# Kernel optimization log

Hardware: AMD Instinct MI355X
Metric: run time of the kernel (lower is better)

Reference implementation:

```python
import math
import jax, jax.numpy as jnp
from jax import lax

D_MODEL = 2048
BATCH = 2
SEQ = 8192
DEPTH = 4
DEC_BATCH = 32
DEC_SEQ = 64
PAST_LEN = 1024

D_SSM = D_MODEL // 2
D_ATT = D_MODEL // 2
D_INNER = D_SSM + D_ATT
SSM_GROUP = 16
N_GROUPS = D_SSM // SSM_GROUP
STATE_DIM = 64
HEAD_DIM = 128
N_HEADS = D_ATT // HEAD_DIM
Q_BLOCK = 128
D_PROJ = 2 * D_SSM + 4 * D_ATT + N_HEADS
EPS = 1e-6
F_BIAS_INIT = 3.0
DT_MIN = 0.001
DT_MAX = 0.1


def _rmsnorm(x, g):
    xf = x.astype(jnp.float32)
    y = xf * lax.rsqrt(jnp.mean(xf * xf, axis=-1, keepdims=True) + EPS)
    return (y * g.astype(jnp.float32)).astype(x.dtype)


def _s5_scan(u, log_dt, a_re, a_im, b_re, b_im, c_re, c_im, d, h0_re, h0_im):
    f32 = jnp.float32
    bsz, L, _ = u.shape
    uf = u.astype(f32).reshape(bsz, L, N_GROUPS, SSM_GROUP)
    dt = jnp.exp(log_dt.astype(f32))[:, None]
    ar = a_re.astype(f32)
    ai = a_im.astype(f32)
    mag = jnp.exp(ar * dt)
    abar_re = mag * jnp.cos(ai * dt)
    abar_im = mag * jnp.sin(ai * dt)
    den = ar * ar + ai * ai
    nr = abar_re - 1.0
    ni = abar_im
    coef_re = (nr * ar + ni * ai) / den
    coef_im = (ni * ar - nr * ai) / den
    bu_re = jnp.einsum('blgc,gpc->blgp', uf, b_re.astype(f32))
    bu_im = jnp.einsum('blgc,gpc->blgp', uf, b_im.astype(f32))
    bb_re = coef_re * bu_re - coef_im * bu_im
    bb_im = coef_re * bu_im + coef_im * bu_re
    if h0_re is not None:
        h0r = h0_re.astype(f32)
        h0i = h0_im.astype(f32)
        bb_re = bb_re.at[:, 0].add(abar_re * h0r - abar_im * h0i)
        bb_im = bb_im.at[:, 0].add(abar_re * h0i + abar_im * h0r)
    a_re_t = jnp.broadcast_to(abar_re, bb_re.shape)
    a_im_t = jnp.broadcast_to(abar_im, bb_im.shape)

    def combine(e1, e2):
        a1r, a1i, b1r, b1i = e1
        a2r, a2i, b2r, b2i = e2
        return (a2r * a1r - a2i * a1i,
                a2r * a1i + a2i * a1r,
                a2r * b1r - a2i * b1i + b2r,
                a2r * b1i + a2i * b1r + b2i)

    _, _, h_re, h_im = lax.associative_scan(combine, (a_re_t, a_im_t, bb_re, bb_im), axis=1)
    y = (jnp.einsum('blgp,gcp->blgc', h_re, c_re.astype(f32))
         - jnp.einsum('blgp,gcp->blgc', h_im, c_im.astype(f32))
         + d.astype(f32) * uf)
    return y.reshape(bsz, L, D_SSM), h_re[:, -1], h_im[:, -1]


def _fox_block(q, cq, qpos, k, v, ck, kpos):
    s = jnp.einsum('bqhd,bkhd->bhqk', q, k).astype(jnp.float32) * (HEAD_DIM ** -0.5)
    s = s + (jnp.transpose(cq, (0, 2, 1))[..., :, None] - jnp.transpose(ck, (0, 2, 1))[..., None, :])
    mask = kpos[None, :] <= qpos[:, None]
    s = jnp.where(mask, s, -jnp.inf)
    p = jax.nn.softmax(s, axis=-1)
    return jnp.einsum('bhqk,bkhd->bqhd', p.astype(v.dtype), v)


def _layer(x, params, past):
    (g, w_in, b_f, qg, kg, log_dt, a_re, a_im, b_re, b_im, c_re, c_im, d,
     w_glu, b_glu, ssm_ng, att_ng, w_out) = params
    bsz, L, _ = x.shape
    h = _rmsnorm(x, g)
    proj = h @ w_in
    splits = [D_SSM, 2 * D_SSM, 2 * D_SSM + D_ATT, 2 * D_SSM + 2 * D_ATT,
              2 * D_SSM + 3 * D_ATT, 2 * D_SSM + 4 * D_ATT]
    u, z_ssm, q, k, v, z_att, f_pre = jnp.split(proj, splits, axis=-1)

    if past is None:
        h0_re, h0_im = None, None
    else:
        h0_re, h0_im = past[3], past[4]
    y_ssm, hT_re, hT_im = _s5_scan(u, log_dt, a_re, a_im, b_re, b_im, c_re, c_im, d, h0_re, h0_im)
    zs = jax.nn.gelu(y_ssm, approximate=False)
    y_ssm = zs * jax.nn.sigmoid(zs @ w_glu.astype(jnp.float32) + b_glu.astype(jnp.float32))
    y_ssm = y_ssm * jax.nn.silu(z_ssm.astype(jnp.float32))
    y_ssm = _rmsnorm(y_ssm, ssm_ng).astype(x.dtype)

    q = _rmsnorm(q.reshape(bsz, L, N_HEADS, HEAD_DIM), qg)
    k = _rmsnorm(k.reshape(bsz, L, N_HEADS, HEAD_DIM), kg)
    v = v.reshape(bsz, L, N_HEADS, HEAD_DIM)
    logf = jax.nn.log_sigmoid(f_pre.astype(jnp.float32) + b_f.astype(jnp.float32))
    if past is None:
        k_all, v_all, logf_all = k, v, logf
        offset = 0
    else:
        k_past, v_past, logf_past = past[0], past[1], past[2]
        k_all = jnp.concatenate([k_past, k.astype(k_past.dtype)], axis=1)
        v_all = jnp.concatenate([v_past, v.astype(v_past.dtype)], axis=1)
        logf_all = jnp.concatenate([logf_past.astype(jnp.float32), logf], axis=1)
        offset = k_past.shape[1]
    c_all = jnp.cumsum(logf_all, axis=1)
    cq = c_all[:, offset:]
    S = k_all.shape[1]
    kpos = jnp.arange(S, dtype=jnp.int32)
    qpos = offset + jnp.arange(L, dtype=jnp.int32)
    q = q.astype(k_all.dtype)
    if L <= Q_BLOCK:
        o = _fox_block(q, cq, qpos, k_all, v_all, c_all, kpos)
    else:
        nblk = L // Q_BLOCK
        qb = jnp.transpose(q.reshape(bsz, nblk, Q_BLOCK, N_HEADS, HEAD_DIM), (1, 0, 2, 3, 4))
        cqb = jnp.transpose(cq.reshape(bsz, nblk, Q_BLOCK, N_HEADS), (1, 0, 2, 3))
        qposb = qpos.reshape(nblk, Q_BLOCK)
        ob = lax.map(lambda a: _fox_block(a[0], a[1], a[2], k_all, v_all, c_all, kpos), (qb, cqb, qposb))
        o = jnp.transpose(ob, (1, 0, 2, 3, 4))
    o = o.reshape(bsz, L, D_ATT).astype(jnp.float32)
    y_att = _rmsnorm(o * jax.nn.silu(z_att.astype(jnp.float32)), att_ng).astype(x.dtype)

    y = jnp.concatenate([y_ssm, y_att], axis=-1)
    x = x + (y @ w_out).astype(x.dtype)
    return x, (k, v, logf, hT_re, hT_im)


def setup_inputs(seed: int = 0) -> dict:
    key = jax.random.key(seed)
    ks = jax.random.split(key, 32)
    f32 = jnp.float32
    nrm = lambda k, shape, scale: jax.random.normal(k, shape, f32) * scale
    x_prompt = nrm(ks[0], (BATCH, SEQ, D_MODEL), 1.0)
    x_sample = nrm(ks[1], (DEC_BATCH, DEC_SEQ, D_MODEL), 1.0)
    cache_k = nrm(ks[2], (DEPTH, DEC_BATCH, PAST_LEN, N_HEADS, HEAD_DIM), 1.0)
    cache_v = nrm(ks[3], (DEPTH, DEC_BATCH, PAST_LEN, N_HEADS, HEAD_DIM), 1.0)
    cache_logf = jax.nn.log_sigmoid(F_BIAS_INIT + nrm(ks[4], (DEPTH, DEC_BATCH, PAST_LEN, N_HEADS), 1.0))
    state_ssm_re = nrm(ks[5], (DEPTH, DEC_BATCH, N_GROUPS, STATE_DIM), 0.1)
    state_ssm_im = nrm(ks[6], (DEPTH, DEC_BATCH, N_GROUPS, STATE_DIM), 0.1)
    norm_gain = 1.0 + nrm(ks[7], (DEPTH, D_MODEL), 0.01)
    w_in = nrm(ks[8], (DEPTH, D_MODEL, D_PROJ), D_MODEL ** -0.5)
    b_f = F_BIAS_INIT + nrm(ks[9], (DEPTH, N_HEADS), 0.1)
    q_norm_gain = 1.0 + nrm(ks[10], (DEPTH, HEAD_DIM), 0.01)
    k_norm_gain = 1.0 + nrm(ks[11], (DEPTH, HEAD_DIM), 0.01)
    ssm_log_dt = jax.random.uniform(ks[12], (DEPTH, N_GROUPS), f32, math.log(DT_MIN), math.log(DT_MAX))
    n_idx = jnp.arange(STATE_DIM, dtype=f32)
    ssm_a_re = -0.5 + nrm(ks[13], (DEPTH, N_GROUPS, STATE_DIM), 0.01)
    ssm_a_im = math.pi * n_idx + nrm(ks[14], (DEPTH, N_GROUPS, STATE_DIM), 0.01)
    ssm_b_re = nrm(ks[15], (DEPTH, N_GROUPS, STATE_DIM, SSM_GROUP), (2 * SSM_GROUP) ** -0.5)
    ssm_b_im = nrm(ks[16], (DEPTH, N_GROUPS, STATE_DIM, SSM_GROUP), (2 * SSM_GROUP) ** -0.5)
    ssm_c_re = nrm(ks[17], (DEPTH, N_GROUPS, SSM_GROUP, STATE_DIM), STATE_DIM ** -0.5)
    ssm_c_im = nrm(ks[18], (DEPTH, N_GROUPS, SSM_GROUP, STATE_DIM), STATE_DIM ** -0.5)
    ssm_d = nrm(ks[19], (DEPTH, N_GROUPS, SSM_GROUP), 1.0)
    w_glu = nrm(ks[20], (DEPTH, D_SSM, D_SSM), D_SSM ** -0.5)
    b_glu = nrm(ks[21], (DEPTH, D_SSM), 0.01)
    ssm_out_norm = 1.0 + nrm(ks[22], (DEPTH, D_SSM), 0.01)
    att_out_norm = 1.0 + nrm(ks[23], (DEPTH, D_ATT), 0.01)
    w_out = nrm(ks[24], (DEPTH, D_INNER, D_MODEL), 0.5 * D_INNER ** -0.5)
    return {"x_prompt": x_prompt, "x_sample": x_sample,
            "cache_k": cache_k, "cache_v": cache_v, "cache_logf": cache_logf,
            "state_ssm_re": state_ssm_re, "state_ssm_im": state_ssm_im,
            "norm_gain": norm_gain, "w_in": w_in, "b_f": b_f,
            "q_norm_gain": q_norm_gain, "k_norm_gain": k_norm_gain,
            "ssm_log_dt": ssm_log_dt, "ssm_a_re": ssm_a_re, "ssm_a_im": ssm_a_im,
            "ssm_b_re": ssm_b_re, "ssm_b_im": ssm_b_im, "ssm_c_re": ssm_c_re, "ssm_c_im": ssm_c_im,
            "ssm_d": ssm_d, "w_glu": w_glu, "b_glu": b_glu,
            "ssm_out_norm": ssm_out_norm, "att_out_norm": att_out_norm, "w_out": w_out}


def reference(x_prompt, x_sample, cache_k, cache_v, cache_logf, state_ssm_re, state_ssm_im,
              norm_gain, w_in, b_f, q_norm_gain, k_norm_gain, ssm_log_dt, ssm_a_re, ssm_a_im,
              ssm_b_re, ssm_b_im, ssm_c_re, ssm_c_im, ssm_d, w_glu, b_glu,
              ssm_out_norm, att_out_norm, w_out):
    xp, xs = x_prompt, x_sample
    kp_l, vp_l, fp_l, hrp_l, hip_l = [], [], [], [], []
    ks_l, vs_l, fs_l, hrs_l, his_l = [], [], [], [], []
    for l in range(DEPTH):
        params = (norm_gain[l], w_in[l], b_f[l], q_norm_gain[l], k_norm_gain[l], ssm_log_dt[l],
                  ssm_a_re[l], ssm_a_im[l], ssm_b_re[l], ssm_b_im[l], ssm_c_re[l], ssm_c_im[l],
                  ssm_d[l], w_glu[l], b_glu[l], ssm_out_norm[l], att_out_norm[l], w_out[l])
        xp, (kp, vp, fp, hrp, hip) = _layer(xp, params, None)
        xs, (kk, vv, ff, hrs, his) = _layer(
            xs, params, (cache_k[l], cache_v[l], cache_logf[l], state_ssm_re[l], state_ssm_im[l]))
        kp_l.append(kp); vp_l.append(vp); fp_l.append(fp); hrp_l.append(hrp); hip_l.append(hip)
        ks_l.append(kk); vs_l.append(vv); fs_l.append(ff); hrs_l.append(hrs); his_l.append(his)
    return (xp, xs,
            jnp.stack(kp_l), jnp.stack(vp_l), jnp.stack(fp_l), jnp.stack(hrp_l), jnp.stack(hip_l),
            jnp.stack(ks_l), jnp.stack(vs_l), jnp.stack(fs_l), jnp.stack(hrs_l), jnp.stack(his_l))
```

## Files before the change

### kernel.hip

```cpp
#include <hip/hip_runtime.h>
#include <cstdio>
#include <cstdint>

constexpr int D_MODEL = 2048, DEPTH = 4, N_HEADS = 8, HEAD_DIM = 128, N_GROUPS = 64, STATE_DIM = 64, SSM_GROUP = 16;
constexpr int P_BATCH = 2, P_SEQ = 8192, S_BATCH = 32, S_SEQ = 64, PAST = 1024;
constexpr int MP = P_BATCH * P_SEQ;
constexpr int MS = S_BATCH * S_SEQ;
constexpr int MROWS = MP + MS;
constexpr int D_HALF = 1024, D_PROJ = 6152, N_IN = 6144;
constexpr int NSUB = MROWS / 16;
constexpr float EPS = 1e-6f;
constexpr float SQRT_HD = 11.313708498984761f;

constexpr size_t MiB = 1u << 20;
constexpr size_t WS_CTL = 0, CTL_ZERO_BYTES = 2 * MiB;
constexpr size_t WS_A16  = 2 * MiB;
constexpr size_t WS_WF   = 3 * MiB;
constexpr size_t WS_WIN  = 4 * MiB;
constexpr size_t WS_WGLU = WS_WIN + 4ull * N_IN * 2048 * 2;
constexpr size_t WS_WOUT = WS_WGLU + 4ull * 1024 * 1024 * 2;
constexpr size_t WS_WT   = WS_WOUT + 4ull * 2048 * 2048 * 2;
constexpr size_t WS_BC   = WS_WT + 4ull * 64 * 128 * 256 * 2;
constexpr size_t WS_XB   = WS_BC + 4ull * 64 * 256 * 384 * 2;
constexpr size_t WS_U    = WS_XB + (size_t)MROWS * 2048 * 2;
// ... 35 lines not shown
#ifndef DUP_GLU
#define DUP_GLU 0
#endif
#ifndef DUP_AS
#define DUP_AS 0
#endif
#ifndef DUP_AP
#define DUP_AP 0
#endif
#ifndef DUP_P0
#define DUP_P0 0
#endif
#ifndef DUP_NORM
#define DUP_NORM 0
#endif
#ifndef ONE_LAUNCH
#define ONE_LAUNCH 1
#endif
namespace pg8 {
#define PG8_LAS __attribute__((address_space(3)))
typedef unsigned short bf16_t;
typedef short bf16x8 __attribute__((ext_vector_type(8)));
typedef float f32x4 __attribute__((ext_vector_type(4)));
typedef unsigned u32x4 __attribute__((ext_vector_type(4)));
constexpr int BM = 256, BK = 64, HALF = 128, HTB = HALF * BK * 2  , STAGE_BYTES = 8 * HTB, NXCD = 8, WGM = 8;

__host__ __device__ __forceinline__ int lds_byte(int r, int c) { const int st = (r >> 4) * 2 + (c >> 5), rr = r & 15, cc = c & 31, ob = rr * 64 + cc * 2; return st * 1024 + (ob ^ (((ob >> 9) & 1) << 5)); }
__host__ __device__ __forceinline__ void stage_rc(int b, int& R, int& C) { const int st = b / 1024, sb = b % 1024, swz = sb ^ (((sb >> 9) & 1) << 5); R = (st >> 1) * 16 + swz / 64; C = (st & 1) * 32 + (swz % 64) / 2; }
__host__ __device__ __forceinline__ int perm32(int rho) { const int n = rho >> 4, i = rho & 15; return 8 * (i >> 2) + 4 * n + (i & 3); }

// ... 133 lines not shown
        const int row0 = u.pm * BM + wr * 64 + fr, c0 = u.pn * BM + wc * 32 + 8 * fq;
        const float* xi = (u.pm < MP / BM) ? xin_p + (size_t)row0 * 2048 : xin_s + (size_t)(row0 - MP) * 2048;
#pragma unroll
        for (int ai = 0; ai < 2; ++ai)
#pragma unroll
            for (int m = 0; m < 4; ++m) { const int ro = ai * HALF + m * 16; float ss = 0.f;
#pragma unroll
                for (int bj = 0; bj < 2; ++bj) { const int col = c0 + bj * HALF;
                    const f32x4 a = *(const f32x4*)(xi + (size_t)ro * 2048 + col) + acc[ai][bj][m][0], b = *(const f32x4*)(xi + (size_t)ro * 2048 + col + 4) + acc[ai][bj][m][1];
                    *(f32x4*)(xout + (size_t)(row0 + ro) * 2048 + col) = a; *(f32x4*)(xout + (size_t)(row0 + ro) * 2048 + col + 4) = b;
                    *(u32x4*)(XB + (size_t)(row0 + ro) * 2048 + col) = pack8f(a, b);
                    ss += (a[0] * a[0] + a[1] * a[1]) + (a[2] * a[2] + a[3] * a[3]) + (b[0] * b[0] + b[1] * b[1]) + (b[2] * b[2] + b[3] * b[3]); }
                ss += __shfl_xor(ss, 16); ss += __shfl_xor(ss, 32);
                if (fq == 0) unsafeAtomicAdd(rowsq_next + row0 + ro, ss); }
    }
};
template <class Epi, class Sched, bool ALIGN_EPI = false, bool SP2 = false>
__device__ __forceinline__ void gemm_phase(PG8_LAS unsigned char* lds, const Gemm g, const Sched& S, const Epi& E) {
    int tid_ = threadIdx.x; asm volatile("" : "+v"(tid_));
    const int tid = tid_, wid = __builtin_amdgcn_readfirstlane(tid >> 6), lane = tid & 63, wr = wid >> 2, wc = wid & 3, fr = lane & 15, fq = lane >> 4;
    const int K = g.K, nt = K / BK;
    unsigned voffA[2], voffB[2];
#pragma unroll
    for (int i = 0; i < 2; ++i) { int R, C; stage_rc(tid * 16 + i * 8192, R, C); const int Rb = Epi::PERM ? ((R & ~31) + perm32(R & 31)) : R;
        voffA[i] = (unsigned)(R * K + C) * 2u; voffB[i] = (unsigned)(Rb * K + C) * 2u; }
    const size_t kstep = (size_t)(BK * 2);
    const size_t hstep = (size_t)HALF * K * 2;
    const size_t tstep = 2 * hstep;
    const unsigned ldsw = (unsigned)wid * 1024u;
    const int aoff = lds_byte(wr * 64 + fr, fq * 8), boff = lds_byte(wc * 32 + fr, fq * 8);
// ... 144 lines not shown
#define XB_SPIN(cond, bar) do { unsigned _sp = 0; while (cond) { __builtin_amdgcn_s_sleep(1); \
    if ((++_sp & 255u) == 0u) { if (xb_ld(&(bar)[XB_TMO])) break; if (_sp > XB_SPIN_CAP) { atomicAdd(&(bar)[XB_TMO], 1u); break; } } } } while (0)

struct XcdBarrier {
    unsigned* bar; unsigned x;
    volatile LAS unsigned* st;
};

__device__ __forceinline__ XcdBarrier xcd_barrier_post(unsigned* bar, volatile LAS unsigned* st) {
    XcdBarrier b; b.bar = bar; b.x = xb_xcc_id(); b.st = st;
    if (threadIdx.x == 0) (void)xb_add(&bar[XB_XCNT(b.x)], 1u);
    return b;
}
__device__ __forceinline__ void xcd_barrier_complete(unsigned* bar, unsigned x, unsigned& nloc, unsigned& nx) {
    const unsigned G = gridDim.x * gridDim.y * gridDim.z;
    unsigned sum, cnt, mine, sp = 0u;
    for (;;) {
        sum = 0u; cnt = 0u; mine = 0u;
#pragma unroll
        for (unsigned j = 0; j < 16; ++j) { const unsigned c = xb_ld(&bar[XB_XCNT(j)]); sum += c; cnt += (c > 0u) ? 1u : 0u; mine = (j == x) ? c : mine; }
        if (sum == G) break;
        __builtin_amdgcn_s_sleep(1);
        if ((++sp & 255u) == 0u) { if (xb_ld(&bar[XB_TMO])) break; if (sp > XB_SPIN_CAP) { atomicAdd(&bar[XB_TMO], 1u); break; } }
    }
    nloc = mine > 0u ? mine : 1u; nx = cnt > 0u ? cnt : 1u;
}

__device__ __forceinline__ void xcd_barrier(const XcdBarrier& b) {
    asm volatile("s_waitcnt vmcnt(0)" ::: "memory");
    __syncthreads();
    if (threadIdx.x == 0) {
        unsigned* bar = b.bar;
        __builtin_amdgcn_s_waitcnt(0);
        unsigned nloc = b.st[0], nx = b.st[1];
        if (nloc == 0u) { xcd_barrier_complete(bar, b.x, nloc, nx); b.st[0] = nloc; b.st[1] = nx; }
        const unsigned old = xb_add(&bar[XB_XSUB(b.x)], 1u);
        const unsigned gen = old / nloc;
        if (old + 1u == (gen + 1u) * nloc) {
            __builtin_amdgcn_fence(__ATOMIC_RELEASE, "agent");
            asm volatile("s_waitcnt vmcnt(0)" ::: "memory");
            const unsigned og = xb_add(&bar[XB_TOP], 1u);
            const unsigned tg = og / nx;
            if (og + 1u == (tg + 1u) * nx) xb_add(&bar[XB_TOPGEN], 1u);
            else XB_SPIN(xb_ld(&bar[XB_TOPGEN]) == tg, bar);
            __builtin_amdgcn_fence(__ATOMIC_ACQUIRE, "agent");
            xb_add(&bar[XB_XGEN(b.x)], 1u);
            asm volatile("s_waitcnt vmcnt(0)" ::: "memory");
// ... 17 lines not shown
    double sp = -7.6471637318198164759e-13;
    sp = sp * r2 + 1.6059043836821614599e-10; sp = sp * r2 - 2.5052108385441718775e-08; sp = sp * r2 + 2.7557319223985890653e-06;
    sp = sp * r2 - 1.9841269841269841270e-04; sp = sp * r2 + 8.3333333333333333333e-03; sp = sp * r2 - 1.6666666666666666667e-01;
    const double sr = r + r * r2 * sp;
    double cp = 4.7794773323873852974e-14;
    cp = cp * r2 - 1.1470745597729724714e-11; cp = cp * r2 + 2.0876756987868098979e-09; cp = cp * r2 - 2.7557319223985890653e-07;
    cp = cp * r2 + 2.4801587301587301587e-05; cp = cp * r2 - 1.3888888888888888889e-03; cp = cp * r2 + 4.1666666666666666667e-02; cp = cp * r2 - 0.5;
    const double cr = 1.0 + r2 * cp;
    const int q = ((int)k) & 3;
    s = (q == 0) ? sr : (q == 1) ? cr : (q == 2) ? -sr : -cr;
    c = (q == 0) ? cr : (q == 1) ? -sr : (q == 2) ? -cr : sr;
}

__device__ __forceinline__ void p0_transpose_item(const float* W, int ldw, int K, bf16* WT, const float* gain, LAS float* scr, int kb, int nb, int lane) {
    const int k0 = 64 * kb, n0 = 32 * nb;
#pragma unroll 8
    for (int i = 0; i < 32; ++i) { const int kk = 2 * i + (lane >> 5); float v = W[(size_t)(k0 + kk) * ldw + n0 + (lane & 31)]; if (gain) v *= gain[k0 + kk]; scr[kk * 33 + (lane & 31)] = v; }
    LDS_WAIT(); asm volatile("" ::: "memory");
    const int c = lane & 7;
#pragma unroll
    for (int j = 0; j < 4; ++j) { const int n = (lane >> 3) + 8 * j; const LAS float* s = scr + (8 * c) * 33 + n;
        v4u o; o.x = pk2(s[0 * 33], s[1 * 33]); o.y = pk2(s[2 * 33], s[3 * 33]); o.z = pk2(s[4 * 33], s[5 * 33]); o.w = pk2(s[6 * 33], s[7 * 33]);
        *(GAS v4u*)(WT + (size_t)(n0 + n) * K + k0 + 8 * c) = o; }
    LDS_WAIT(); asm volatile("" ::: "memory");
}

__device__ __forceinline__ void p0_s5_item(int l, int g, const float* const* in, bf16* WT, bf16* BC, float* A16, float* UB, LAS float* scr, int tid) {
    LAS float* PWR = scr; LAS float* PWI = scr + 1088; LAS float* BPR = scr + 2176; LAS float* BPI = scr + 3200;
    LAS float* CR = scr + 4224; LAS float* CI = scr + 5248; LAS float* KL = scr + 6272; LAS float* DD = scr + 10368;
    const int lg = l * 64 + g;
    if (tid < 64) {
        const int p = tid;
// ... 61 lines not shown
    constexpr int I_IN = 32 * 192, I_GLU = 16 * 32, I_OUT = 32 * 64, PER_L = I_IN + I_GLU + I_OUT;
    for (int it = gw; it < DEPTH * PER_L; it += NGW) { const int l = it / PER_L; int r = it - l * PER_L;
        if (r < I_IN) { p0_transpose_item(in[8] + (size_t)l * 2048 * D_PROJ, D_PROJ, 2048, (bf16*)(ws + WS_WIN) + (size_t)l * N_IN * 2048, in[7] + l * 2048, scr, r / 192, r % 192, lane); continue; } r -= I_IN;
        if (r < I_GLU) { p0_transpose_item(in[20] + (size_t)l * 1024 * 1024, 1024, 1024, (bf16*)(ws + WS_WGLU) + (size_t)l * 1024 * 1024, nullptr, scr, r / 32, r % 32, lane); continue; } r -= I_GLU;
        { const int kb = r / 64; const float* gn = (kb < 16) ? in[22] + l * 1024 : in[23] + l * 1024 - 1024;
          p0_transpose_item(in[24] + (size_t)l * 2048 * 2048, 2048, 2048, (bf16*)(ws + WS_WOUT) + (size_t)l * 2048 * 2048, gn, scr, kb, r % 64, lane); } }
    for (int it = gw; it < DEPTH * 16; it += NGW) { const int l = it >> 4, h = it & 15; bf16* wf = (bf16*)(ws + WS_WF) + (size_t)it * 2048;
        for (int k = lane; k < 2048; k += 64) { const float v = (h < 8) ? in[7][l * 2048 + k] * in[8][((size_t)l * 2048 + k) * D_PROJ + N_IN + h] : 0.f; wf[k] = (bf16)f2bf(v); } }
    float* rowsq0 = (float*)(ws + WS_CTL) + CW_ROWSQ;
    for (int m = gw; m < MROWS; m += NGW) { const float* xr = (m < MP) ? in[0] + (size_t)m * 2048 : in[1] + (size_t)(m - MP) * 2048;
        p0_row_item(xr, (bf16*)(ws + WS_XB) + (size_t)m * 2048, rowsq0 + m, lane); }
}

__device__ __forceinline__ float log_sigmoid(float x) { return (x >= 0.f) ? -log1pf(expf(-x)) : x - log1pf(expf(x)); }

__device__ __forceinline__ void fpre_item(int item, const bf16* XB, const bf16* WF, const float* rowsq, const float* bfv, float* LOGF, float* out_p, float* out_s, int lane) {
    const int row0 = item * 16, fr = lane & 15, fq = lane >> 4;
    const bf16* a = XB + (size_t)(row0 + fr) * 2048 + 8 * fq; const bf16* b = WF + (size_t)fr * 2048 + 8 * fq;
    f32x4 acc = {0.f, 0.f, 0.f, 0.f};
#pragma unroll 8
    for (int kk = 0; kk < 64; ++kk) { const bf16x8 av = *(const bf16x8*)(a + kk * 32), bv = *(const bf16x8*)(b + kk * 32); acc = MFMA16(av, bv, acc); }
    if (fr < 8) {
#pragma unroll
        for (int i = 0; i < 4; ++i) { const int row = row0 + 4 * fq + i; const float rs = rsqrtf(rowsq[row] * (1.0f / 2048.0f) + EPS);
            const float lf = log_sigmoid(acc[i] * rs + bfv[fr]); LOGF[row * 8 + fr] = lf;
            if (row < MP) out_p[row * 8 + fr] = lf; else out_s[(row - MP) * 8 + fr] = lf; } }
}

__device__ __forceinline__ void e16_item(int item, const bf16* U, const bf16* WT, float* E16, int lane) {
    const int nh = item & 1, t2 = item >> 1, jb = t2 % 36, g = t2 / 36, r32 = lane & 31, hi = lane >> 5;
    const bf16* bp = U + ((size_t)g * MROWS + (size_t)(jb * 32 + r32) * 16) * 16 + 8 * hi;
    const bf16* ap = WT + ((size_t)(g * 128 + nh * 64 + r32)) * 256 + 8 * hi;
    f32x16 acc0 = {}, acc1 = {};
#pragma unroll 4
    for (int s = 0; s < 16; ++s) { const bf16x8 b = *(const bf16x8*)(bp + 16 * s); const bf16x8 a0 = *(const bf16x8*)(ap + 16 * s), a1 = *(const bf16x8*)(ap + 32 * 256 + 16 * s);
        acc0 = MFMA32(a0, b, acc0); acc1 = MFMA32(a1, b, acc1); }
// ... 119 lines not shown

__device__ __forceinline__ float sumsq8(v4u a) { float s = 0.f;
    s += bf2f(a.x & 0xffffu) * bf2f(a.x & 0xffffu) + __uint_as_float(a.x & 0xffff0000u) * __uint_as_float(a.x & 0xffff0000u);
    s += bf2f(a.y & 0xffffu) * bf2f(a.y & 0xffffu) + __uint_as_float(a.y & 0xffff0000u) * __uint_as_float(a.y & 0xffff0000u);
    s += bf2f(a.z & 0xffffu) * bf2f(a.z & 0xffffu) + __uint_as_float(a.z & 0xffff0000u) * __uint_as_float(a.z & 0xffff0000u);
    s += bf2f(a.w & 0xffffu) * bf2f(a.w & 0xffffu) + __uint_as_float(a.w & 0xffff0000u) * __uint_as_float(a.w & 0xffff0000u);
    return s; }
__device__ __forceinline__ unsigned scale2(unsigned w, float s) { return pk2(bf2f(w & 0xffffu) * s, __uint_as_float(w & 0xffff0000u) * s); }
__device__ __forceinline__ v4u scale8(v4u a, float s) { v4u o; o.x = scale2(a.x, s); o.y = scale2(a.y, s); o.z = scale2(a.z, s); o.w = scale2(a.w, s); return o; }
__device__ __forceinline__ void norm_row_item(bf16* yrow, int lane) {
    GAS v4u* p = (GAS v4u*)yrow + lane;
    const v4u a0 = p[0], a1 = p[64], b0 = p[128], b1 = p[192];
    const float ss = wave_sum(sumsq8(a0) + sumsq8(a1)), sa = wave_sum(sumsq8(b0) + sumsq8(b1));
    const float rs = rsqrtf(ss * (1.0f / 1024.0f) + EPS), ra = rsqrtf(sa * (1.0f / 1024.0f) + EPS);
    p[0] = scale8(a0, rs); p[64] = scale8(a1, rs); p[128] = scale8(b0, ra); p[192] = scale8(b1, ra);
}

namespace fox {
constexpr int NW = 8, QBLK = 32, KVBLK = 64, QB = NW * QBLK, D = 128, PITCH = 1024;
constexpr int SHM_V = KVBLK * D * 2, SHM_K = KVBLK * D * 2;
constexpr int LDS_ATT = 2 * SHM_V + 2 * SHM_K + NW * 64 * 4;
constexpr float SCALE = 0.08838834764831845f, THR = 8.f;
typedef short s16x4 __attribute__((ext_vector_type(4)));
#define KSWZ(row, colB) ((row) * 256 + ((colB) ^ (((row) & 7) << 4)))
#define SBAR() __builtin_amdgcn_sched_barrier(0)
__device__ __forceinline__ int v_st(int k, int c) { const int kk = (k & ~0xC) | ((k & 4) << 1) | ((k & 8) >> 1); return ((kk >> 3) * 4 + (c >> 5)) * 512 + ((kk & 7) * 32 + (c & 31)) * 2; }
__device__ __forceinline__ int v_rd_base(int lane) { return ((lane & 3) << 3) | (((lane >> 2) & 3) << 6) | (((lane >> 4) & 1) << 5) | (((lane >> 5) & 1) << 8); }
constexpr int v_rd_off(int d0, int ks, int half) { return d0 * 512 + ks * 4096 + half * 2048; }
__device__ __forceinline__ unsigned cvtpk(float lo, float hi) { unsigned r; asm volatile("v_cvt_pk_bf16_f32 %0, %1, %2" : "=v"(r) : "v"(lo), "v"(hi)); return r; }
__device__ __forceinline__ bf16x8 pack8(f32x4 a, f32x4 b) { v4u w = {cvtpk(a[0], a[1]), cvtpk(a[2], a[3]), cvtpk(b[0], b[1]), cvtpk(b[2], b[3])}; return *reinterpret_cast<bf16x8*>(&w); }
// ... 225 lines not shown
#undef RESC
}
#undef ROW
#undef VMW
#undef VMWN
#undef SLOAD_H
#undef SWRITE_HK
#undef SWRITE_HV
#undef SWRITE_H
#undef KSWZ
#undef SBAR
}
#define STAGE_B_PHASES \
          \
        if (IN(ph + 3)) { PHASE_PTRS; const bf16* BCl = (const bf16*)(ws + WS_BC) + (size_t)l * 64 * 256 * 384; \
            for (int rep_ = 0; rep_ < 1 + DUP_S5; ++rep_) for (int it = gw; it < 64 * 36 * 2; it += NGW) sc_item(it, Ub, HS, BCl, ZS, lane); } \
        SEAM(ph + 3); \
          \
        if (IN(ph + 4)) { PHASE_PTRS; \
            pg8::Gemm g{ZS, (const bf16*)(ws + WS_WGLU) + (size_t)l * 1024 * 1024, MROWS, 1024, 1024}; pg8::StaticOrder S; S.init(MROWS, 1024, G, (int)blockIdx.x); \
            pg8::EpiGlu E{ws, inp[21] + l * 1024}; \
            for (int rep_ = 0; rep_ < 1 + DUP_GLU; ++rep_) pg8::gemm_phase<pg8::EpiGlu, pg8::StaticOrder, true, true>(lds + RING_OFF, g, S, E); \
        } \
        SEAM(ph + 4); \
          \
        if (IN(ph + 5)) { PHASE_PTRS; \
            bf16x8 qone = {0, 0, 0, 0, 0, 0, 0, 0}; if ((tid & 32) == 0) { qone[0] = (short)0x3F80; qone[1] = (short)0x3F80; qone[2] = (short)0x3F80; } \
            for (int rep_ = 0; rep_ < 1 + DUP_AS; ++rep_) for (int u = vcu; u < 256; u += G) fox::fox_sample_unit(u >> 3, u & 7, ((const int*)(ws + WS_JLO + 2048))[u], inp[2] + (size_t)l * 32 * PAST * 1024, inp[3] + (size_t)l * 32 * PAST * 1024, Kb, Vb, Qb, KBS, SZA, YN, (char*)lds_raw, qone); \
            fox::prompt_attn(vcu, G, Qb, Kb, Vb, KBP, SZA, YN, (const int*)(ws + WS_JLO), (char*)lds_raw, qone); \
            if (DUP_AP) { int v2_ = vcu; asm volatile("" : "+s"(v2_)); fox::prompt_attn(v2_, G, Qb, Kb, Vb, KBP, SZA, YN, (const int*)(ws + WS_JLO), (char*)lds_raw, qone); } \
        } \
        SEAM(ph + 5); \
          \
        if (IN(ph + 6)) { PHASE_PTRS; for (int rep_ = 0; rep_ < 1 + DUP_NORM; ++rep_) for (int m = gw; m < MROWS; m += NGW) norm_row_item(YN + (size_t)m * 2048, lane); } \
        SEAM(ph + 6); \
          \
        if (IN(ph + 7)) { PHASE_PTRS; \
            pg8::Gemm g{YN, (const bf16*)(ws + WS_WOUT) + (size_t)l * 2048 * 2048, MROWS, 2048, 2048}; pg8::StaticOrder S; S.init(MROWS, 2048, G, (int)blockIdx.x); \
            pg8::EpiOut E{l == 0 ? inp[0] : (const float*)out, l == 0 ? inp[1] : (const float*)(out + O_YS), out, ws, l}; \
            pg8::gemm_phase<pg8::EpiOut, pg8::StaticOrder, true, true>(lds + RING_OFF, g, S, E); \
        } \
        SEAM(ph + 7); \


constexpr int PH_PER_LAYER = 8, N_PHASES = 1 + DEPTH * PH_PER_LAYER;

struct Args { const float* in[25]; float* out; unsigned char* ws; int ph_lo, ph_hi; };
__global__ void __launch_bounds__(NWAVES * 64, 2) fwd_kernel(Args args) {
    extern __shared__ __attribute__((aligned(16))) unsigned char lds_raw[];
    LAS unsigned char* lds = (LAS unsigned char*)lds_raw;
    const int tid0 = threadIdx.x;
    const int G = gridDim.x; const int bx = blockIdx.x; const int vcu = (G % 8 == 0) ? (bx % 8) * (G / 8) + bx / 8 : bx;
    unsigned* ctl = (unsigned*)(args.ws + WS_CTL);
    volatile LAS unsigned* MISC = (volatile LAS unsigned*)(lds + MISC_OFF);
    if (tid0 < 32) MISC[tid0] = 0u;
    __syncthreads();
    const int lo = args.ph_lo, hi = args.ph_hi;
// ... 14 lines not shown
#define YN ((bf16*)(ws + WS_YN))
#define E16 ((float*)(ws + WS_E16))
#define HS ((bf16*)(ws + WS_HS))
#define LOGF ((float*)(ws + WS_LOGF))
#define KBP ((bf16*)(ws + WS_KBP))
#define KBS ((bf16*)(ws + WS_KBS))

    if (IN(0)) { PHASE_PTRS; p0_prologue(inp, ws, lds, tid, wave, lane, vcu, G); if (DUP_P0) { __syncthreads(); int v2_ = vcu; asm volatile("" : "+s"(v2_)); p0_prologue(inp, ws, lds, tid, wave, lane, v2_, G); } }
    SEAM(0);

    for (int l = 0; l < N_LAYERS_RUN; ++l) {
        const int ph = 1 + l * PH_PER_LAYER;
        if (IN(ph + 0)) { PHASE_PTRS;
            pg8::Gemm g{XB, (const bf16*)(ws + WS_WIN) + (size_t)l * N_IN * 2048, MROWS, N_IN, 2048}; pg8::StaticOrder S; S.init(MROWS, N_IN, G, (int)blockIdx.x);
            pg8::EpiIn E{ws, out, inp[10] + l * 128, inp[11] + l * 128, l, (LAS float*)(lds + RED_OFF)};
            for (int rep_ = 0; rep_ < 1 + DUP_IN; ++rep_) pg8::gemm_phase<pg8::EpiIn, pg8::StaticOrder, true, true>(lds + RING_OFF, g, S, E);
        }
        SEAM(ph + 0);
        if (IN(ph + 1)) { PHASE_PTRS;
            const bf16* WTl = (const bf16*)(ws + WS_WT) + (size_t)l * 64 * 128 * 256;
            for (int rep_ = 0; rep_ < 1 + DUP_S5; ++rep_)
            for (int it = gw; it < 64 * 36 * 2; it += NGW) e16_item(it, Ub, WTl, E16, lane);
            for (int rep_ = 0; rep_ < 1 + DUP_S5; ++rep_)
            for (int it = gw; it < MROWS / 16; it += NGW) fpre_item(it, XB, (const bf16*)(ws + WS_WF) + (size_t)l * 16 * 2048, rowsq + (size_t)l * MROWS, inp[9] + l * 8, LOGF,
                                                                out + O_LFP + (size_t)l * MP * 8, out + O_LFS + (size_t)l * MS * 8, lane);
        }
        SEAM(ph + 1);
        if (IN(ph + 2)) { PHASE_PTRS;
            const float* A16l = (const float*)(ws + WS_A16) + (size_t)l * 64 * 64 * 2;
            for (int rep_ = 0; rep_ < 1 + DUP_S5; ++rep_) {
            for (int it = vcu; it < 128 + 16; it += G) {
                if (it < 128) carry_prompt_item(it, E16, A16l, HS, out + O_HRP + (size_t)l * 2 * 64 * 64, out + O_HIP + (size_t)l * 2 * 64 * 64, (LAS float*)(lds + RING_OFF), wave, lane);
                else cumsum_prompt_item(it - 128, LOGF, KBP, (int*)(ws + WS_JLO), 2.0f * ((const float*)(ws + WS_UB))[l] + ACP_T, (LAS float*)(lds + RING_OFF), tid, wave, lane);
            }
            for (int it = gw; it < 2048 + 256; it += NGW) {
                if (it < 2048) carry_sample_item(it, E16, A16l, inp[5] + (size_t)l * 32 * 64 * 64, inp[6] + (size_t)l * 32 * 64 * 64, HS, out + O_HRS + (size_t)l * 32 * 64 * 64, out + O_HIS + (size_t)l * 32 * 64 * 64, lane);
                else cumsum_sample_item(it - 2048, inp[4] + (size_t)l * 32 * PAST * 8, LOGF, KBS, (int*)(ws + WS_JLO + 2048), 2.0f * ((const float*)(ws + WS_UB))[l] + ACP_T, lane);
            } }
        }
        SEAM(ph + 2);
        STAGE_B_PHASES
    }
#undef IN
#undef SEAM
}
// ... 28 lines not shown
```

Before: 5.212 ms.

## Rebalance S5/fpre work across phases and merge GLU GEMM with attention phase

Moves the forget-gate projection (fpre) into the input-GEMM phase, run by the lightly loaded blocks that have fewer GEMM tiles, with the forget weights staged in LDS. Replaces the per-wave e16 and sc items with block-level items that stage the shared operand in LDS and use 32x32 MFMAs. Merges the GLU GEMM phase into the attention phase under a custom tile order, removing one grid barrier per layer. Also vectorises the prologue weight transpose and adds disabled-by-default timing-probe macros (DUP_*, EpiNull). The aim is less barrier idling and fewer redundant global loads, at the cost of more LDS use and tighter coupling of the GLU schedule to a 256-block grid.

```diff
diff --git a/kernel.hip b/kernel.hip
--- a/kernel.hip
+++ b/kernel.hip
@@ -73,6 +73,30 @@
 #ifndef DUP_NORM
 #define DUP_NORM 0
 #endif
+#ifndef DUP_OUT
+#define DUP_OUT 0
+#endif
+#ifndef DUP_BAR
+#define DUP_BAR 0
+#endif
+#ifndef DUP_INN
+#define DUP_INN 0
+#endif
+#ifndef DUP_INO
+#define DUP_INO 0
+#endif
+#ifndef DUP_S5A
+#define DUP_S5A 0
+#endif
+#ifndef DUP_S5B
+#define DUP_S5B 0
+#endif
+#ifndef DUP_S5C
+#define DUP_S5C 0
+#endif
+#ifndef DUP_S5F
+#define DUP_S5F 0
+#endif
 #ifndef ONE_LAUNCH
 #define ONE_LAUNCH 1
 #endif
@@ -236,6 +260,30 @@
                 ss += __shfl_xor(ss, 16); ss += __shfl_xor(ss, 32);
                 if (fq == 0) unsafeAtomicAdd(rowsq_next + row0 + ro, ss); }
     }
+};
+
+struct EpiNull {
+    static constexpr bool PERM = true, AFTER_DRAIN = false;
+    __device__ __forceinline__ void operator()(const f32x4 (&acc)[2][2][4][2], const Unit& u, int wr, int wc, int fr, int fq) const {
+#pragma unroll
+        for (int ai = 0; ai < 2; ++ai)
+#pragma unroll
+            for (int bj = 0; bj < 2; ++bj)
+#pragma unroll
+                for (int m = 0; m < 4; ++m) { f32x4 a = acc[ai][bj][m][0], b = acc[ai][bj][m][1]; asm volatile("" :: "v"(a), "v"(b)); }
+    }
+};
+
+struct GluOrder {
+    int v, G;
+    __device__ __forceinline__ bool next(int i, Unit& u) const {
+        int L;
+        if (G == 256) { if (i == 0) L = v; else if (i == 1 && (v & 15) < 2) L = 256 + (v >> 4) * 2 + (v & 15); else return false; }
+        else { L = i * G + v; if (L >= 288) return false; }
+        u.pm = L >> 2; u.pn = L & 3; return true;
+    }
+    __device__ __forceinline__ void a_ready(const Unit&) const {}
+    __device__ __forceinline__ void done(const Unit&) const {}
 };
 template <class Epi, class Sched, bool ALIGN_EPI = false, bool SP2 = false>
 __device__ __forceinline__ void gemm_phase(PG8_LAS unsigned char* lds, const Gemm g, const Sched& S, const Epi& E) {
@@ -410,6 +458,7 @@
 }
 __device__ __forceinline__ void xcd_barrier_complete(unsigned* bar, unsigned x, unsigned& nloc, unsigned& nx) {
     const unsigned G = gridDim.x * gridDim.y * gridDim.z;
+    asm volatile("" : "+s"(x));
     unsigned sum, cnt, mine, sp = 0u;
     for (;;) {
         sum = 0u; cnt = 0u; mine = 0u;
@@ -426,7 +475,7 @@
     asm volatile("s_waitcnt vmcnt(0)" ::: "memory");
     __syncthreads();
     if (threadIdx.x == 0) {
-        unsigned* bar = b.bar;
+        unsigned* bar = b.bar; asm volatile("" : "+s"(bar));
         __builtin_amdgcn_s_waitcnt(0);
         unsigned nloc = b.st[0], nx = b.st[1];
         if (nloc == 0u) { xcd_barrier_complete(bar, b.x, nloc, nx); b.st[0] = nloc; b.st[1] = nx; }
@@ -474,8 +523,12 @@
 
 __device__ __forceinline__ void p0_transpose_item(const float* W, int ldw, int K, bf16* WT, const float* gain, LAS float* scr, int kb, int nb, int lane) {
     const int k0 = 64 * kb, n0 = 32 * nb;
-#pragma unroll 8
-    for (int i = 0; i < 32; ++i) { const int kk = 2 * i + (lane >> 5); float v = W[(size_t)(k0 + kk) * ldw + n0 + (lane & 31)]; if (gain) v *= gain[k0 + kk]; scr[kk * 33 + (lane & 31)] = v; }
+    f32x4 v[8]; float gn[8];
+#pragma unroll
+    for (int i = 0; i < 8; ++i) { const int idx = i * 64 + lane, kk = idx >> 3, n4 = idx & 7; v[i] = *(const GAS f32x4*)(W + (size_t)(k0 + kk) * ldw + n0 + 4 * n4); gn[i] = gain ? gain[k0 + kk] : 1.0f; }
+#pragma unroll
+    for (int i = 0; i < 8; ++i) { const int idx = i * 64 + lane, kk = idx >> 3, n4 = idx & 7; LAS float* d = scr + kk * 33 + 4 * n4;
+        d[0] = v[i][0] * gn[i]; d[1] = v[i][1] * gn[i]; d[2] = v[i][2] * gn[i]; d[3] = v[i][3] * gn[i]; }
     LDS_WAIT(); asm volatile("" ::: "memory");
     const int c = lane & 7;
 #pragma unroll
@@ -567,12 +620,20 @@
 
 __device__ __forceinline__ float log_sigmoid(float x) { return (x >= 0.f) ? -log1pf(expf(-x)) : x - log1pf(expf(x)); }
 
-__device__ __forceinline__ void fpre_item(int item, const bf16* XB, const bf16* WF, const float* rowsq, const float* bfv, float* LOGF, float* out_p, float* out_s, int lane) {
+__device__ __forceinline__ void fpre_stage_wf(const bf16* WF, LAS unsigned char* lds, int tid) {
+    for (int c = tid; c < 8 * 256; c += 512) { const int r = c >> 8, kc = c & 255; *(LAS v4u*)(lds + r * 4112 + kc * 16) = *(const GAS v4u*)(WF + (size_t)r * 2048 + kc * 8); }
+    LDS_WAIT(); __syncthreads();
+}
+__device__ __forceinline__ void fpre_item(int item, const bf16* XB, const LAS unsigned char* wfl, const float* rowsq, const float* bfv, float* LOGF, float* out_p, float* out_s, int lane) {
     const int row0 = item * 16, fr = lane & 15, fq = lane >> 4;
-    const bf16* a = XB + (size_t)(row0 + fr) * 2048 + 8 * fq; const bf16* b = WF + (size_t)fr * 2048 + 8 * fq;
+    const bf16* a = XB + (size_t)(row0 + fr) * 2048 + 8 * fq; const LAS unsigned char* b = wfl + (fr & 7) * 4112 + fq * 16;
     f32x4 acc = {0.f, 0.f, 0.f, 0.f};
-#pragma unroll 8
-    for (int kk = 0; kk < 64; ++kk) { const bf16x8 av = *(const bf16x8*)(a + kk * 32), bv = *(const bf16x8*)(b + kk * 32); acc = MFMA16(av, bv, acc); }
+#pragma unroll 1
+    for (int kh = 0; kh < 2; ++kh) { bf16x8 av[32];
+#pragma unroll
+        for (int kk = 0; kk < 32; ++kk) av[kk] = *(const bf16x8*)(a + (kh * 32 + kk) * 32);
+#pragma unroll
+        for (int kk = 0; kk < 32; ++kk) { const bf16x8 bv = *(const LAS bf16x8*)(b + (kh * 32 + kk) * 64); acc = MFMA16(av[kk], bv, acc); } }
     if (fr < 8) {
 #pragma unroll
         for (int i = 0; i < 4; ++i) { const int row = row0 + 4 * fq + i; const float rs = rsqrtf(rowsq[row] * (1.0f / 2048.0f) + EPS);
@@ -722,6 +783,57 @@
     const float ss = wave_sum(sumsq8(a0) + sumsq8(a1)), sa = wave_sum(sumsq8(b0) + sumsq8(b1));
     const float rs = rsqrtf(ss * (1.0f / 1024.0f) + EPS), ra = rsqrtf(sa * (1.0f / 1024.0f) + EPS);
     p[0] = scale8(a0, rs); p[64] = scale8(a1, rs); p[128] = scale8(b0, ra); p[192] = scale8(b1, ra);
+}
+
+__device__ __forceinline__ void sc_block_item(int item, const bf16* U, const bf16* HS, const bf16* BC, bf16* ZS, LAS unsigned char* lds, int tid, int wave, int lane) {
+    const int g = item >> 2, nq = item & 3, r32 = lane & 31, hi = lane >> 5;
+    const bf16* src = BC + ((size_t)(g * 256 + nq * 64)) * 384;
+    for (int c = tid; c < 64 * 48; c += 512) { const int r = c / 48, kc = c - r * 48; *(LAS v4u*)(lds + r * 784 + kc * 16) = *(const GAS v4u*)(src + (size_t)r * 384 + kc * 8); }
+    LDS_WAIT(); __syncthreads();
+    const LAS unsigned char* ap = lds + r32 * 784 + hi * 16;
+#pragma unroll 1
+    for (int jb = wave; jb < 36; jb += 8) {
+        const int j = jb * 32 + r32;
+        const bf16* bu = U + ((size_t)g * MROWS + (size_t)j * 16) * 16 + 8 * hi;
+        const bf16* bh = HS + ((size_t)j * 64 + g) * 128 + 8 * hi;
+        bf16x8 bf[24];
+#pragma unroll
+        for (int s = 0; s < 16; ++s) bf[s] = *(const bf16x8*)(bu + 16 * s);
+#pragma unroll
+        for (int s = 0; s < 8; ++s) bf[16 + s] = *(const bf16x8*)(bh + 16 * s);
+        f32x16 acc0 = {}, acc1 = {};
+#pragma unroll
+        for (int s = 0; s < 24; ++s) { const bf16x8 a0 = *(const LAS bf16x8*)(ap + s * 32), a1 = *(const LAS bf16x8*)(ap + 32 * 784 + s * 32);
+            acc0 = MFMA32(a0, bf[s], acc0); acc1 = MFMA32(a1, bf[s], acc1); }
+#define SC_STORE(ACC, nb) do { _Pragma("unroll") for (int rq = 0; rq < 4; ++rq) { const int n0 = nq * 64 + (nb) * 32 + 8 * rq + 4 * hi; const int t = n0 >> 4, c0 = n0 & 15; \
+        const pg8::f32x2 ga = pg8::gelu_pk((pg8::f32x2){ACC[4 * rq], ACC[4 * rq + 1]}), gb = pg8::gelu_pk((pg8::f32x2){ACC[4 * rq + 2], ACC[4 * rq + 3]}); \
+        v2u w; w.x = pg8::cvt_pk_bf16(ga.x, ga.y); w.y = pg8::cvt_pk_bf16(gb.x, gb.y); *(GAS v2u*)(ZS + (size_t)(16 * j + t) * 1024 + g * 16 + c0) = w; } } while (0)
+        SC_STORE(acc0, 0); SC_STORE(acc1, 1);
+#undef SC_STORE
+    }
+    __syncthreads();
+}
+__device__ __forceinline__ void e16_block_item(int item, const bf16* U, const bf16* WT, float* E16, LAS unsigned char* lds, int tid, int wave, int lane) {
+    const int g = item >> 2, nq = item & 3, r32 = lane & 31, hi = lane >> 5;
+    const bf16* src = WT + ((size_t)(g * 128 + nq * 32)) * 256;
+    for (int c = tid; c < 32 * 32; c += 512) { const int r = c >> 5, kc = c & 31; *(LAS v4u*)(lds + r * 528 + kc * 16) = *(const GAS v4u*)(src + (size_t)r * 256 + kc * 8); }
+    LDS_WAIT(); __syncthreads();
+    const LAS unsigned char* ap = lds + r32 * 528 + hi * 16;
+#pragma unroll 1
+    for (int jb = wave; jb < 36; jb += 8) {
+        const int j = jb * 32 + r32;
+        const bf16* bu = U + ((size_t)g * MROWS + (size_t)j * 16) * 16 + 8 * hi;
+        bf16x8 bf[16];
+#pragma unroll
+        for (int s = 0; s < 16; ++s) bf[s] = *(const bf16x8*)(bu + 16 * s);
+        f32x16 acc = {};
+#pragma unroll
+        for (int s = 0; s < 16; ++s) { const bf16x8 a0 = *(const LAS bf16x8*)(ap + s * 32); acc = MFMA32(a0, bf[s], acc); }
+        float* ep = E16 + ((size_t)j * 64 + g) * 128 + nq * 32 + 4 * hi;
+#pragma unroll
+        for (int rq = 0; rq < 4; ++rq) *(f32x4*)(ep + 8 * rq) = (f32x4){acc[4 * rq], acc[4 * rq + 1], acc[4 * rq + 2], acc[4 * rq + 3]};
+    }
+    __syncthreads();
 }
 
 namespace fox {
@@ -977,23 +1089,19 @@
 #define STAGE_B_PHASES \
           \
         if (IN(ph + 3)) { PHASE_PTRS; const bf16* BCl = (const bf16*)(ws + WS_BC) + (size_t)l * 64 * 256 * 384; \
-            for (int rep_ = 0; rep_ < 1 + DUP_S5; ++rep_) for (int it = gw; it < 64 * 36 * 2; it += NGW) sc_item(it, Ub, HS, BCl, ZS, lane); } \
+            for (int rep_ = 0; rep_ < 1 + DUP_S5C; ++rep_) for (int it = vcu; it < 256; it += G) sc_block_item(it, Ub, HS, BCl, ZS, lds + RING_OFF, tid, wave, lane); } \
         SEAM(ph + 3); \
           \
         if (IN(ph + 4)) { PHASE_PTRS; \
-            pg8::Gemm g{ZS, (const bf16*)(ws + WS_WGLU) + (size_t)l * 1024 * 1024, MROWS, 1024, 1024}; pg8::StaticOrder S; S.init(MROWS, 1024, G, (int)blockIdx.x); \
-            pg8::EpiGlu E{ws, inp[21] + l * 1024}; \
-            for (int rep_ = 0; rep_ < 1 + DUP_GLU; ++rep_) pg8::gemm_phase<pg8::EpiGlu, pg8::StaticOrder, true, true>(lds + RING_OFF, g, S, E); \
-        } \
-        SEAM(ph + 4); \
-          \
-        if (IN(ph + 5)) { PHASE_PTRS; \
+            { pg8::Gemm g{ZS, (const bf16*)(ws + WS_WGLU) + (size_t)l * 1024 * 1024, MROWS, 1024, 1024}; pg8::GluOrder S{vcu, G}; \
+              pg8::EpiGlu E{ws, inp[21] + l * 1024}; \
+              for (int rep_ = 0; rep_ < 1 + DUP_GLU; ++rep_) pg8::gemm_phase<pg8::EpiGlu, pg8::GluOrder, true, true>(lds + RING_OFF, g, S, E); } \
             bf16x8 qone = {0, 0, 0, 0, 0, 0, 0, 0}; if ((tid & 32) == 0) { qone[0] = (short)0x3F80; qone[1] = (short)0x3F80; qone[2] = (short)0x3F80; } \
             for (int rep_ = 0; rep_ < 1 + DUP_AS; ++rep_) for (int u = vcu; u < 256; u += G) fox::fox_sample_unit(u >> 3, u & 7, ((const int*)(ws + WS_JLO + 2048))[u], inp[2] + (size_t)l * 32 * PAST * 1024, inp[3] + (size_t)l * 32 * PAST * 1024, Kb, Vb, Qb, KBS, SZA, YN, (char*)lds_raw, qone); \
             fox::prompt_attn(vcu, G, Qb, Kb, Vb, KBP, SZA, YN, (const int*)(ws + WS_JLO), (char*)lds_raw, qone); \
             if (DUP_AP) { int v2_ = vcu; asm volatile("" : "+s"(v2_)); fox::prompt_attn(v2_, G, Qb, Kb, Vb, KBP, SZA, YN, (const int*)(ws + WS_JLO), (char*)lds_raw, qone); } \
         } \
-        SEAM(ph + 5); \
+        SEAM(ph + 4); \
           \
         if (IN(ph + 6)) { PHASE_PTRS; for (int rep_ = 0; rep_ < 1 + DUP_NORM; ++rep_) for (int m = gw; m < MROWS; m += NGW) norm_row_item(YN + (size_t)m * 2048, lane); } \
         SEAM(ph + 6); \
@@ -1001,9 +1109,12 @@
         if (IN(ph + 7)) { PHASE_PTRS; \
             pg8::Gemm g{YN, (const bf16*)(ws + WS_WOUT) + (size_t)l * 2048 * 2048, MROWS, 2048, 2048}; pg8::StaticOrder S; S.init(MROWS, 2048, G, (int)blockIdx.x); \
             pg8::EpiOut E{l == 0 ? inp[0] : (const float*)out, l == 0 ? inp[1] : (const float*)(out + O_YS), out, ws, l}; \
+            if (DUP_OUT) { pg8::EpiNull EN; pg8::Gemm gn = g; pg8::StaticOrder Sn = S; if (DUP_INO) { gn.A = XB; gn.Bt = (const bf16*)(ws + WS_WIN) + (size_t)l * N_IN * 2048; gn.N = N_IN; Sn.init(MROWS, N_IN, G, (int)blockIdx.x); } \
+                pg8::gemm_phase<pg8::EpiNull, pg8::StaticOrder, true, true>(lds + RING_OFF, gn, Sn, EN); } \
             pg8::gemm_phase<pg8::EpiOut, pg8::StaticOrder, true, true>(lds + RING_OFF, g, S, E); \
         } \
         SEAM(ph + 7); \
+        if (DUP_BAR && IN(ph + 7) && multi) { for (int xb_ = 0; xb_ < 8; ++xb_) xcd_barrier(bar); } \
 
 
 constexpr int PH_PER_LAYER = 8, N_PHASES = 1 + DEPTH * PH_PER_LAYER;
@@ -1048,21 +1159,23 @@
         if (IN(ph + 0)) { PHASE_PTRS;
             pg8::Gemm g{XB, (const bf16*)(ws + WS_WIN) + (size_t)l * N_IN * 2048, MROWS, N_IN, 2048}; pg8::StaticOrder S; S.init(MROWS, N_IN, G, (int)blockIdx.x);
             pg8::EpiIn E{ws, out, inp[10] + l * 128, inp[11] + l * 128, l, (LAS float*)(lds + RED_OFF)};
+            if (DUP_INN) { pg8::EpiNull EN; pg8::gemm_phase<pg8::EpiNull, pg8::StaticOrder, true, true>(lds + RING_OFF, g, S, EN); }
             for (int rep_ = 0; rep_ < 1 + DUP_IN; ++rep_) pg8::gemm_phase<pg8::EpiIn, pg8::StaticOrder, true, true>(lds + RING_OFF, g, S, E);
+            { const int nun = (MROWS / 256) * (N_IN / 256), rem = nun % G, first = rem, nlight = G - rem; const int c = (int)blockIdx.x;
+              if (c >= first) { fpre_stage_wf((const bf16*)(ws + WS_WF) + (size_t)l * 16 * 2048, lds + RING_OFF, tid);
+                for (int it = (c - first) * NWAVES + wave; it < MROWS / 16; it += nlight * NWAVES)
+                  fpre_item(it, XB, lds + RING_OFF, rowsq + (size_t)l * MROWS, inp[9] + l * 8, LOGF, out + O_LFP + (size_t)l * MP * 8, out + O_LFS + (size_t)l * MS * 8, lane); } }
         }
         SEAM(ph + 0);
         if (IN(ph + 1)) { PHASE_PTRS;
             const bf16* WTl = (const bf16*)(ws + WS_WT) + (size_t)l * 64 * 128 * 256;
-            for (int rep_ = 0; rep_ < 1 + DUP_S5; ++rep_)
-            for (int it = gw; it < 64 * 36 * 2; it += NGW) e16_item(it, Ub, WTl, E16, lane);
-            for (int rep_ = 0; rep_ < 1 + DUP_S5; ++rep_)
-            for (int it = gw; it < MROWS / 16; it += NGW) fpre_item(it, XB, (const bf16*)(ws + WS_WF) + (size_t)l * 16 * 2048, rowsq + (size_t)l * MROWS, inp[9] + l * 8, LOGF,
-                                                                out + O_LFP + (size_t)l * MP * 8, out + O_LFS + (size_t)l * MS * 8, lane);
+            for (int rep_ = 0; rep_ < 1 + DUP_S5A; ++rep_)
+            for (int it = vcu; it < 256; it += G) e16_block_item(it, Ub, WTl, E16, lds + RING_OFF, tid, wave, lane);
         }
         SEAM(ph + 1);
         if (IN(ph + 2)) { PHASE_PTRS;
             const float* A16l = (const float*)(ws + WS_A16) + (size_t)l * 64 * 64 * 2;
-            for (int rep_ = 0; rep_ < 1 + DUP_S5; ++rep_) {
+            for (int rep_ = 0; rep_ < 1 + DUP_S5B; ++rep_) {
             for (int it = vcu; it < 128 + 16; it += G) {
                 if (it < 128) carry_prompt_item(it, E16, A16l, HS, out + O_HRP + (size_t)l * 2 * 64 * 64, out + O_HIP + (size_t)l * 2 * 64 * 64, (LAS float*)(lds + RING_OFF), wave, lane);
                 else cumsum_prompt_item(it - 128, LOGF, KBP, (int*)(ws + WS_JLO), 2.0f * ((const float*)(ws + WS_UB))[l] + ACP_T, (LAS float*)(lds + RING_OFF), tid, wave, lane);
```

Measured after the change: 4.525 ms. 1.15x faster.
